# Kernel optimization log

Hardware: AMD Instinct MI355X
Metric: run time of the kernel (lower is better)

## Reference

```python
import jax, jax.numpy as jnp
from jax import lax
import numpy as np

D_MODEL = 2048
BATCH = 4
SEQ = 4096
DEPTH = 4

CTX_LEN = 256
GRID_W = 64
EPS = 1e-6
F_MIN = 1e-30
N_MOD = 6

HEAD_DIM = 128
ATTN_HEADS = 8
ATTN_KV_HEADS = 2
ATTN_GROUP = ATTN_HEADS // ATTN_KV_HEADS
ATTN_Q_BLOCK = 128
ROPE_THETA = 10000.0
ATTN_Q_W = ATTN_HEADS * HEAD_DIM
ATTN_KV_W = ATTN_KV_HEADS * HEAD_DIM

HG_HEADS = 4
HG_DK = 128
HG_DV = 128
HG_CHUNK = 16
HG_K_W = HG_HEADS * HG_DK
HG_V_W = HG_HEADS * HG_DV

SG_GROUPS = 4
SG_DIM = 128
SG_CHUNK = 128
SG_W = SG_GROUPS * SG_DIM

D_MIX = ATTN_Q_W + HG_V_W + SG_W
IN_SIZES = (ATTN_Q_W, ATTN_KV_W, ATTN_KV_W, HG_K_W, HG_K_W, HG_K_W, HG_V_W, HG_V_W, SG_W, SG_W)
IN_COLS = 5120

D_FF = 5632
CONV_W = 3


def rms_norm(x, g):
    xf = x.astype(jnp.float32)
    y = xf * lax.rsqrt(jnp.mean(xf * xf, axis=-1, keepdims=True) + EPS)
    return (y * g.astype(jnp.float32)).astype(x.dtype)


def axial_rope_tables(n_tokens):
    rows = n_tokens // GRID_W
    row = jnp.repeat(jnp.arange(rows, dtype=jnp.float32), GRID_W)
    col = jnp.tile(jnp.arange(GRID_W, dtype=jnp.float32), rows)
    n_freq = HEAD_DIM // 4
    inv = ROPE_THETA ** (-jnp.arange(n_freq, dtype=jnp.float32) / n_freq)
    ang = jnp.concatenate([row[:, None] * inv, col[:, None] * inv], axis=-1)
    return jnp.cos(ang), jnp.sin(ang)


def apply_rope(x, cos, sin):
    xf = x.astype(jnp.float32).reshape(*x.shape[:-1], HEAD_DIM // 2, 2)
    x1, x2 = xf[..., 0], xf[..., 1]
    cs, sn = cos[None, :, None, :], sin[None, :, None, :]
    out = jnp.stack([x1 * cs - x2 * sn, x1 * sn + x2 * cs], axis=-1)
    return out.reshape(x.shape).astype(x.dtype)


def gqa_softmax(q, k, v):
    s = jnp.einsum('bqkgd,bskd->bkgqs', q, k).astype(jnp.float32) * (HEAD_DIM ** -0.5)
    p = jax.nn.softmax(s, axis=-1).astype(v.dtype)
    return jnp.einsum('bkgqs,bskd->bqkgd', p, v)


def latent_attention(q, k_all, v_all):
    B, T, H, Dh = q.shape
    nb = T // ATTN_Q_BLOCK
    qb = q.reshape(B, nb, ATTN_Q_BLOCK, ATTN_KV_HEADS, ATTN_GROUP, Dh).transpose(1, 0, 2, 3, 4, 5)
    o = lax.map(lambda qblk: gqa_softmax(qblk, k_all, v_all), qb)
    return o.transpose(1, 0, 2, 3, 4, 5).reshape(B, T, H * Dh)


def context_attention(q, k, v):
    B, L, H, Dh = q.shape
    o = gqa_softmax(q.reshape(B, L, ATTN_KV_HEADS, ATTN_GROUP, Dh), k, v)
    return o.reshape(B, L, H * Dh)


def hgrn_lower_bounds(lb_param):
    p = jax.nn.softmax(lb_param.astype(jnp.float32), axis=1)
    return jnp.cumsum(p, axis=1) - p[:, :1]


def hgrn2_gates(f_raw, lb):
    z = f_raw.astype(jnp.float32)
    lb = lb.reshape(HG_HEADS, HG_DK)
    f = lb + (1.0 - lb) * jax.nn.sigmoid(z)
    log_f = jnp.log(jnp.maximum(f, F_MIN))
    k = (1.0 - lb) * jax.nn.sigmoid(-z)
    return log_f, k


def gla_chunkwise(q, k, v, log_f, s0):
    B, T, H, K = q.shape
    V = v.shape[-1]
    C = HG_CHUNK
    N = T // C
    q, k, log_f = [a.reshape(B, N, C, H, K) for a in (q, k, log_f)]
    v = v.reshape(B, N, C, H, V)
    b = jnp.cumsum(log_f, axis=2)
    tri = jnp.tril(jnp.ones((C, C), dtype=bool))[None, None, :, :, None, None]
    diff = b[:, :, :, None] - b[:, :, None, :]
    decay = jnp.where(tri, jnp.exp(jnp.where(tri, diff, 0.0)), 0.0)
    scores = jnp.einsum('bnthk,bnshk,bntshk->bnhts', q, k, decay)
    o_intra = jnp.einsum('bnhts,bnshv->bnthv', scores, v)
    b_last = b[:, :, -1]
    q_dec = q * jnp.exp(b)
    k_dec = k * jnp.exp(b_last[:, :, None] - b)

    def step(S, xs):
        qd, kd, vv, dl = xs
        o = jnp.einsum('bthk,bhkv->bthv', qd, S)
        S = S * dl[..., None] + jnp.einsum('bthk,bthv->bhkv', kd, vv)
        return S, o

    xs = tuple(jnp.moveaxis(a, 1, 0) for a in (q_dec, k_dec, v, jnp.exp(b_last)))
    s_fin, o_inter = lax.scan(step, s0, xs)
    o = o_intra + jnp.moveaxis(o_inter, 0, 1)
    return o.reshape(B, T, H, V), s_fin


def hgrn2_direction(q_l, i_l, f_l, q_c, i_c, f_c, lb):
    B = q_l.shape[0]
    s0 = jnp.zeros((B, HG_HEADS, HG_DK, HG_DV), jnp.float32)
    logf_c, k_c = hgrn2_gates(f_c, lb)
    o_c, s_ctx = gla_chunkwise(q_c, k_c, i_c, logf_c, s0)
    logf_l, k_l = hgrn2_gates(f_l, lb)
    o_l, _ = gla_chunkwise(q_l, k_l, i_l, logf_l, s_ctx)
    return o_l, o_c


def spatial_gating(u, v, norm_g, w_s, b_s):
    B, T, _ = u.shape
    N = T // SG_CHUNK
    u = jax.nn.gelu(u)
    v = rms_norm(jax.nn.gelu(v).reshape(B, T, SG_GROUPS, SG_DIM), norm_g.reshape(SG_GROUPS, SG_DIM))
    v = v.reshape(B, N, SG_CHUNK, SG_GROUPS, SG_DIM)
    mixed = jnp.einsum('gts,bnsgd->bntgd', w_s, v) + b_s.T[:, :, None]
    return u * mixed.reshape(B, T, SG_W)


def conv_ffn(h, w_up, conv_w, conv_b, w_down):
    T = h.shape[1]
    up = h @ w_up
    pad = jnp.pad(up, ((0, 0), (CONV_W // 2, CONV_W // 2), (0, 0)))
    y = conv_b + sum(pad[:, j:j + T] * conv_w[j] for j in range(CONV_W))
    gate, val = jnp.split(y, 2, axis=-1)
    return (jax.nn.silu(gate) * val) @ w_down


def token_mixers(h, hc, w_in, q_g, k_g, lb_f, lb_b, hg_g, sg_g, sg_w, sg_b, cos, sin, need_ctx):
    B, T, _ = h.shape
    L = hc.shape[1]
    splits = np.cumsum(IN_SIZES)[:-1].tolist()
    (aq, ak, av, hq, hff, hfb, hi, hgt, su, sv) = jnp.split(h @ w_in, splits, axis=-1)
    (aqc, akc, avc, hqc, hffc, hfbc, hic, hgtc, suc, svc) = jnp.split(hc @ w_in, splits, axis=-1)

    q = apply_rope(rms_norm(aq.reshape(B, T, ATTN_HEADS, HEAD_DIM), q_g), cos, sin)
    k = apply_rope(rms_norm(ak.reshape(B, T, ATTN_KV_HEADS, HEAD_DIM), k_g), cos, sin)
    v = av.reshape(B, T, ATTN_KV_HEADS, HEAD_DIM)
    kc = rms_norm(akc.reshape(B, L, ATTN_KV_HEADS, HEAD_DIM), k_g)
    vc = avc.reshape(B, L, ATTN_KV_HEADS, HEAD_DIM)
    attn = latent_attention(q, jnp.concatenate([k, kc], axis=1), jnp.concatenate([v, vc], axis=1))

    def heads(a, d):
        return a.astype(jnp.float32).reshape(a.shape[0], a.shape[1], -1, d)
    flip = lambda a: jnp.flip(a, axis=1)
    q_l, i_l = jax.nn.silu(heads(hq, HG_DK)), heads(hi, HG_DV)
    q_c, i_c = jax.nn.silu(heads(hqc, HG_DK)), heads(hic, HG_DV)
    ff_l, fb_l, ff_c, fb_c = heads(hff, HG_DK), heads(hfb, HG_DK), heads(hffc, HG_DK), heads(hfbc, HG_DK)
    o_f, oc_f = hgrn2_direction(q_l, i_l, ff_l, q_c, i_c, ff_c, lb_f)
    o_b, oc_b = hgrn2_direction(flip(q_l), flip(i_l), flip(fb_l), flip(q_c), flip(i_c), flip(fb_c), lb_b)
    hg_out = (rms_norm(o_f + flip(o_b), hg_g).reshape(B, T, HG_V_W)
              * jax.nn.silu(hgt.astype(jnp.float32))).astype(h.dtype)

    sg = spatial_gating(su, sv, sg_g, sg_w, sg_b)

    mix = jnp.concatenate([attn, hg_out, sg], axis=-1)
    if not need_ctx:
        return mix, None
    qc = rms_norm(aqc.reshape(B, L, ATTN_HEADS, HEAD_DIM), q_g)
    attn_c = context_attention(qc, kc, vc)
    hg_c = (rms_norm(oc_f + flip(oc_b), hg_g).reshape(B, L, HG_V_W)
            * jax.nn.silu(hgtc.astype(jnp.float32))).astype(hc.dtype)
    sg_c = spatial_gating(suc, svc, sg_g, sg_w, sg_b)
    mix_c = jnp.concatenate([attn_c, hg_c, sg_c], axis=-1)
    return mix, mix_c


def setup_inputs(seed: int = 0) -> dict:
    key = jax.random.key(seed)
    ks = jax.random.split(key, 24)
    nrm = lambda k, shape, s: jax.random.normal(k, shape, jnp.float32) * s
    L = DEPTH
    return {
        "x": nrm(ks[0], (BATCH, SEQ, D_MODEL), 1.0),
        "c": nrm(ks[1], (BATCH, D_MODEL), 1.0),
        "ctx": nrm(ks[2], (BATCH, CTX_LEN, D_MODEL), 1.0),
        "c_ctx": nrm(ks[3], (D_MODEL,), 1.0),
        "w_ada": nrm(ks[4], (L, D_MODEL, N_MOD * D_MODEL), 0.5 * D_MODEL ** -0.5),
        "b_ada": nrm(ks[5], (L, N_MOD * D_MODEL), 0.02),
        "norm1_g": 1.0 + nrm(ks[6], (L, D_MODEL), 0.02),
        "w_in": nrm(ks[7], (L, D_MODEL, IN_COLS), D_MODEL ** -0.5),
        "q_norm_g": 1.0 + nrm(ks[8], (L, HEAD_DIM), 0.02),
        "k_norm_g": 1.0 + nrm(ks[9], (L, HEAD_DIM), 0.02),
        "hg_lower_bounds": nrm(ks[10], (2, L, HG_K_W), 0.1),
        "hg_norm_g": 1.0 + nrm(ks[11], (L, HG_DV), 0.02),
        "sg_norm_g": 1.0 + nrm(ks[12], (L, SG_W), 0.02),
        "sg_w": nrm(ks[13], (L, SG_GROUPS, SG_CHUNK, SG_CHUNK), SG_CHUNK ** -0.5),
        "sg_b": 1.0 + nrm(ks[14], (L, SG_GROUPS, SG_CHUNK), 0.02),
        "w_out": nrm(ks[15], (L, D_MIX, D_MODEL), D_MIX ** -0.5),
        "norm2_g": 1.0 + nrm(ks[16], (L, D_MODEL), 0.02),
        "w_up": nrm(ks[17], (L, D_MODEL, 2 * D_FF), D_MODEL ** -0.5),
        "conv_w": nrm(ks[18], (L, CONV_W, 2 * D_FF), CONV_W ** -0.5),
        "conv_b": nrm(ks[19], (L, 2 * D_FF), 0.02),
        "w_down": nrm(ks[20], (L, D_FF, D_MODEL), D_FF ** -0.5),
        "final_norm_g": 1.0 + nrm(ks[21], (D_MODEL,), 0.02),
    }


def reference(x, c, ctx, c_ctx, w_ada, b_ada, norm1_g, w_in, q_norm_g, k_norm_g,
              hg_lower_bounds, hg_norm_g, sg_norm_g, sg_w, sg_b, w_out,
              norm2_g, w_up, conv_w, conv_b, w_down, final_norm_g):
    B, T, _ = x.shape
    cos, sin = axial_rope_tables(T)
    lbs = hgrn_lower_bounds(hg_lower_bounds)
    silu_c = jax.nn.silu(c)
    silu_cc = jax.nn.silu(c_ctx)
    cx = ctx
    for l in range(DEPTH):
        need_ctx = l < DEPTH - 1
        mod = (silu_c @ w_ada[l] + b_ada[l]).reshape(B, N_MOD, 1, D_MODEL)
        mod_c = (silu_cc @ w_ada[l] + b_ada[l]).reshape(N_MOD, D_MODEL)

        h = rms_norm(x, norm1_g[l]) * (1.0 + mod[:, 1]) + mod[:, 0]
        hc = rms_norm(cx, norm1_g[l]) * (1.0 + mod_c[1]) + mod_c[0]
        mix, mix_c = token_mixers(h, hc, w_in[l], q_norm_g[l], k_norm_g[l], lbs[0, l], lbs[1, l],
                                  hg_norm_g[l], sg_norm_g[l], sg_w[l], sg_b[l], cos, sin, need_ctx)
        x = x + mod[:, 2] * (mix @ w_out[l])

        h2 = rms_norm(x, norm2_g[l]) * (1.0 + mod[:, 4]) + mod[:, 3]
        x = x + mod[:, 5] * conv_ffn(h2, w_up[l], conv_w[l], conv_b[l], w_down[l])

        if need_ctx:
            cx = cx + mod_c[2] * (mix_c @ w_out[l])
            hc2 = rms_norm(cx, norm2_g[l]) * (1.0 + mod_c[4]) + mod_c[3]
            cx = cx + mod_c[5] * conv_ffn(hc2, w_up[l], conv_w[l], conv_b[l], w_down[l])
    return rms_norm(x, final_norm_g)
```

## Files before the change

kernel.hip:

```cpp
#include <hip/hip_runtime.h>
#include <cstdio>
#include <cstdint>
#ifndef MK_ONE_LAUNCH
#define MK_ONE_LAUNCH 1
#endif
namespace pg8 {
#define PG8_LAS __attribute__((address_space(3)))
typedef unsigned short bf16_t;
typedef short bf16x8 __attribute__((ext_vector_type(8)));
typedef float f32x4 __attribute__((ext_vector_type(4)));
typedef unsigned u32x4 __attribute__((ext_vector_type(4)));
constexpr int BM = 256, BK = 64, HALF = 128, HTB = HALF * BK * 2  , STAGE_BYTES = 8 * HTB, NXCD = 8, WGM = 8;

__host__ __device__ __forceinline__ int lds_byte(int r, int c) { const int st = (r >> 4) * 2 + (c >> 5), rr = r & 15, cc = c & 31, ob = rr * 64 + cc * 2; return st * 1024 + (ob ^ (((ob >> 9) & 1) << 5)); }
__host__ __device__ __forceinline__ void stage_rc(int b, int& R, int& C) { const int st = b / 1024, sb = b % 1024, swz = sb ^ (((sb >> 9) & 1) << 5); R = (st >> 1) * 16 + swz / 64; C = (st & 1) * 32 + (swz % 64) / 2; }
__host__ __device__ __forceinline__ int perm32(int rho) { const int n = rho >> 4, i = rho & 15; return 8 * (i >> 2) + 4 * n + (i & 3); }

struct Unit { int pm, pn; };
struct Gemm { const bf16_t* A; const bf16_t* Bt; int M, N, K; };

struct StaticOrder {
    int nM, nN, nwg, G, c;
    __host__ __device__ void init(int M, int N, int G_, int c_) { nM = M / BM; nN = N / BM; nwg = nM * nN; G = G_; c = c_; }
    __host__ __device__ bool next(int i, Unit& u) const {
// ... 286 lines not shown
            const unsigned tg = og / nx;
            if (og + 1u == (tg + 1u) * nx) xb_add(&bar[XB_TOPGEN], 1u);
            else XB_SPIN(xb_ld(&bar[XB_TOPGEN]) == tg, bar);
            __builtin_amdgcn_fence(__ATOMIC_ACQUIRE, "agent");
            xb_add(&bar[XB_XGEN(b.x)], 1u);
            asm volatile("s_waitcnt vmcnt(0)" ::: "memory");
        } else {
            XB_SPIN(xb_ld(&bar[XB_XGEN(b.x)]) == gen, bar);
            __builtin_amdgcn_fence(__ATOMIC_ACQUIRE, "agent");
            asm volatile("s_waitcnt vmcnt(0)" ::: "memory");
        }
    }
    __syncthreads();
}

struct TileOrder : pg8::StaticOrder {
    bool skip;
    __device__ void init2(int N, int G_, int c_, bool skip_) { skip = skip_; init(skip_ ? NB * SEQ : R, N, G_, c_); }
    __device__ bool next(int i, pg8::Unit& u) const { if (!pg8::StaticOrder::next(i, u)) return false; if (skip) u.pm += u.pm >> 4; return true; }
};
__device__ __forceinline__ unsigned cvt_pk2(float lo, float hi) { return cvtpk_rne(lo, hi); }
template <bool MAKE_H>
struct EpiResGate {
    static constexpr bool PERM = false, AFTER_DRAIN = false;
    float* X; const float* mod_l; int jg; bf16* H; const float* gs; float* rs;
    const float* xin; const float* cin;
    __device__ __forceinline__ void operator()(const pg8::f32x4 (&acc)[2][2][4][2], const pg8::Unit& u, int wr, int wc, int fr, int fq) const {
        const int b = u.pm / 17, jt = u.pm - b * 17, mrow = (jt == 16 ? 4 : b);
        const float* gp = mod_l + (size_t)mrow * NMODC + (size_t)jg * DM;
        const float* gsp = gs + (size_t)mrow * DM;
        const int col0 = u.pn * 256 + wc * 32 + 4 * fq;
        pg8::f32x4 gv[2][2];
#pragma unroll
        for (int bj = 0; bj < 2; ++bj)
#pragma unroll
            for (int n = 0; n < 2; ++n) gv[bj][n] = *(const pg8::f32x4*)(gp + col0 + bj * 128 + n * 16);
#pragma unroll
        for (int ai = 0; ai < 2; ++ai)
#pragma unroll
            for (int m = 0; m < 4; ++m) { const int row = u.pm * 256 + ai * 128 + wr * 64 + m * 16 + fr; const size_t off = (size_t)row * DM + col0; float ss = 0.f;
                const float* src = xin ? (jt == 16 ? cin + ((size_t)b * CTXL + (row - u.pm * 256)) * DM : xin + ((size_t)b * SEQ + jt * 256 + (row - u.pm * 256)) * DM) + col0 : X + off;
#pragma unroll
                for (int bj = 0; bj < 2; ++bj)
#pragma unroll
                    for (int n = 0; n < 2; ++n) { pg8::f32x4* p = (pg8::f32x4*)(X + off + bj * 128 + n * 16); const pg8::f32x4 xn = *(const pg8::f32x4*)(src + bj * 128 + n * 16) + gv[bj][n] * acc[ai][bj][m][n]; *p = xn;
                        if (MAKE_H) { ss += (xn[0] * xn[0] + xn[1] * xn[1]) + (xn[2] * xn[2] + xn[3] * xn[3]);
                            const pg8::f32x4 hv = xn * *(const pg8::f32x4*)(gsp + col0 + bj * 128 + n * 16);
                            v2u w; w.x = cvt_pk2(hv[0], hv[1]); w.y = cvt_pk2(hv[2], hv[3]); *(v2u*)(H + off + bj * 128 + n * 16) = w; } }
                if (MAKE_H) { ss += __shfl_xor(ss, 16); ss += __shfl_xor(ss, 32); if (fq == 0) unsafeAtomicAdd(rs + row, ss); }
                if (m & 1) asm volatile("" ::: "memory"); }
    }
};
struct EpiBf16N {
    static constexpr bool PERM = true, AFTER_DRAIN = false;
    bf16* O; int ldc; const float* rs; const float* sw;
    __device__ __forceinline__ void operator()(const pg8::f32x4 (&acc)[2][2][4][2], const pg8::Unit& u, int wr, int wc, int fr, int fq) const {
        const int b = u.pm / 17, jt = u.pm - b * 17, mrow = (jt == 16 ? 4 : b);
        const int row0 = u.pm * 256 + wr * 64 + fr, col0 = u.pn * 256 + wc * 32 + 8 * fq;
        const float* swp = sw + (size_t)mrow * ldc + col0;
        pg8::f32x4 bv[2][2];
#pragma unroll
        for (int bj = 0; bj < 2; ++bj)
#pragma unroll
            for (int n = 0; n < 2; ++n) bv[bj][n] = *(const pg8::f32x4*)(swp + bj * 128 + 4 * n);
#pragma unroll
        for (int ai = 0; ai < 2; ++ai)
#pragma unroll
            for (int m = 0; m < 4; ++m) { const int row = row0 + ai * 128 + m * 16; const float rstd = 1.0f / sqrtf(rs[row] * (1.f / DM) + EPS);
                bf16* rowp = O + (size_t)row * ldc + col0;
#pragma unroll
                for (int bj = 0; bj < 2; ++bj) { const pg8::f32x4 v0 = acc[ai][bj][m][0] * rstd + bv[bj][0], v1 = acc[ai][bj][m][1] * rstd + bv[bj][1];
// ... 146 lines not shown
        LAS float* red = red0 + par * (8 * 5 * 256);
        v4f acc[5];
#pragma unroll
        for (int r = 0; r < 5; ++r) acc[r] = (v4f){0.f, 0.f, 0.f, 0.f};
#pragma unroll 16
        for (int k = 0; k < 64; ++k) {
            const v4f w = *(const v4f*)(wp + (size_t)k * NMODC);
#pragma unroll
            for (int r = 0; r < 5; ++r) { const float s = sc[r * DM + kbase + k]; acc[r] += w * s; }
        }
#pragma unroll
        for (int r = 0; r < 5; ++r) *(LAS v4f*)(red + (wave * 5 + r) * 256 + 4 * lane) = acc[r];
        LDS_BAR();
        for (int o = tid; o < 1280; o += NTHR) { const int r = o >> 8, ci = o & 255; float s = (kq == 0) ? bada[l * NMODC + n0 + ci] : 0.f;
#pragma unroll
            for (int w = 0; w < 8; ++w) s += red[(w * 5 + r) * 256 + ci];
            unsafeAtomicAdd(MOD + (size_t)(l * 5 + r) * NMODC + n0 + ci, s); }
    }
    LDS_BAR();
}
template <bool SWACC>
__device__ __forceinline__ void p0_transpose_item(const float* W, int K, int N, bf16* WT, LAS float* scr, int item, int lane, float* sw, const float* sh) {
    const int nblk = N / 32, kb = item / nblk, nb = item % nblk, k0 = 64 * kb, n0 = 32 * nb;
#pragma unroll 8
    for (int i = 0; i < 32; ++i) { const int kk = 2 * i + (lane >> 5); scr[kk * 33 + (lane & 31)] = W[(size_t)(k0 + kk) * N + n0 + (lane & 31)]; }
    LDS_WAIT(); asm volatile("" ::: "memory");
    const int c = lane & 7;
#pragma unroll
    for (int j = 0; j < 4; ++j) { const int n = (lane >> 3) + 8 * j; const LAS float* s = scr + (8 * c) * 33 + n;
        v4u o; o.x = pk2(s[0 * 33], s[1 * 33]); o.y = pk2(s[2 * 33], s[3 * 33]); o.z = pk2(s[4 * 33], s[5 * 33]); o.w = pk2(s[6 * 33], s[7 * 33]);
        *(GAS v4u*)(WT + (size_t)(n0 + n) * K + k0 + 8 * c) = o; }
    if (SWACC) {
        const int n = lane & 31, kh = lane >> 5; float s5[5] = {0.f, 0.f, 0.f, 0.f, 0.f};
        const float* shp = sh + k0 + 32 * kh; const LAS float* tp = scr + (32 * kh) * 33 + n;
#pragma unroll
        for (int q = 0; q < 8; ++q) { const float w0 = tp[(4 * q) * 33], w1 = tp[(4 * q + 1) * 33], w2 = tp[(4 * q + 2) * 33], w3 = tp[(4 * q + 3) * 33];
#pragma unroll
            for (int r = 0; r < 5; ++r) { const v4f s = *(const v4f*)(shp + (size_t)r * NMODC + 4 * q); s5[r] += (s.x * w0 + s.y * w1) + (s.z * w2 + s.w * w3); } }
#pragma unroll
        for (int r = 0; r < 5; ++r) { s5[r] += __shfl_xor(s5[r], 32); if (lane < 32) unsafeAtomicAdd(sw + (size_t)r * N + n0 + n, s5[r]); }
    }
    LDS_WAIT(); asm volatile("" ::: "memory");
}
constexpr int CI_IN = (DM / 64) * (INC / 32), CI_OUT = (DM / 64) * (DM / 32), CI_UP = (DM / 64) * (UPC / 32), CI_DN = (DFF / 64) * (DM / 32);
template <int SEL>
__device__ __forceinline__ void convert_item(int l, int r, kptr_t kp, unsigned char* ws, LAS float* scr, int lane);
template <int SEL> constexpr int convert_count() { return ((SEL & 1) ? CI_IN : 0) + ((SEL & 2) ? CI_OUT : 0) + ((SEL & 4) ? CI_UP : 0) + ((SEL & 8) ? CI_DN : 0); }
__device__ __forceinline__ void norm_phase(const float* X, bf16* H, const float* g, const float* mod_l, int jshift, int jscale, bool skip_ctx, int gw, int NGW, int lane) {
// ... 193 lines not shown
    if ((s & 7) < NSC - 1) {
        float* slot = HS + (size_t)s * 16384;
#pragma unroll
        for (int kt = 0; kt < 8; ++kt)
#pragma unroll
            for (int r = 0; r < 4; ++r) slot[(16 * kt + 4 * c4 + r) * 128 + 16 * wave + l15] = acc[kt][r];
        if (wave == 0 && l15 == 0) {
#pragma unroll
            for (int kt = 0; kt < 8; ++kt) *(v4f*)(HD + (size_t)s * 128 + 16 * kt + 4 * c4) = dprod[kt];
        }
    }
    LDS_BAR();
    }
#undef PRE_LOAD
}
constexpr int HU_Q = 0, HU_K = 8192, HU_P = 16384, HU_D = 18432, HU_SLOT = 18944, HU_OT = 2 * HU_SLOT + 1024  ;
template <bool WITH_OUT>
__device__ __forceinline__ void hgrn_unit2(int chain, int sc, const unsigned char* QF, const unsigned char* KF, const unsigned char* VF, const unsigned char* PF, const float* DF,
                                           float* HS, float* HD, bf16* HO, LAS unsigned char* L, int tid, int lane, int wave) {
    static_assert(WITH_OUT, "the local-state recurrence lives in hgrn_pre now");
    const int dir = chain & 1, bh = chain >> 1, b = bh >> 2, h = bh & 3, c4 = lane >> 4, l15 = lane & 15;
    v4f acc[8];
    const size_t item0 = (size_t)chain * NCH + sc * SCH;
    v4u rqA, rkA, rpA, rdA, vfA, rqB, rkB, rpB, rdB, vfB, vf;
#define HU_LOAD(S_, it_) do { rq##S_ = *(const v4u*)(QF + (it_) * 8192 + tid * 16); rk##S_ = *(const v4u*)(KF + (it_) * 8192 + tid * 16); \
        if (tid < 128) rp##S_ = *(const v4u*)(PF + (it_) * 2048 + tid * 16); if (tid < 32) rd##S_ = *(const v4u*)((const unsigned char*)DF + (it_) * 512 + tid * 16); \
        vf##S_ = ((const v4u*)(VF + (it_) * 8192))[wave * 64 + lane]; } while (0)
#define HU_WRITE(S_, s_) do { LAS unsigned char* sl_ = L + (s_) * HU_SLOT; *(LAS v4u*)(sl_ + HU_Q + tid * 16) = rq##S_; *(LAS v4u*)(sl_ + HU_K + tid * 16) = rk##S_; \
        if (tid < 128) *(LAS v4u*)(sl_ + HU_P + tid * 16) = rp##S_; if (tid < 32) *(LAS v4u*)(sl_ + HU_D + tid * 16) = rd##S_; } while (0)
#define HU_FLUSH(step_) do { const int t_ = tid >> 4; const int row_ = hg_row(b, dir, 32 * (sc * SCH + (step_)) + t_); \
        *(v4u*)(HO + ((size_t)dir * R + row_) * 512 + h * 128 + 8 * (tid & 15)) = *(const LAS v4u*)(L + HU_OT + ((step_) & 1) * 8192 + tid * 16); } while (0)
#define HU_COMPUTE(step_) do { const LAS unsigned char* sl = L + ((step_) & 1) * HU_SLOT; \
        v4u sb[4]; \
        _Pragma("unroll") for (int ks = 0; ks < 4; ++ks) { sb[ks].x = cvtpk_hw(acc[2 * ks][0], acc[2 * ks][1]); sb[ks].y = cvtpk_hw(acc[2 * ks][2], acc[2 * ks][3]); \
            sb[ks].z = cvtpk_hw(acc[2 * ks + 1][0], acc[2 * ks + 1][1]); sb[ks].w = cvtpk_hw(acc[2 * ks + 1][2], acc[2 * ks + 1][3]); } \
        _Pragma("unroll") for (int mt = 0; mt < 2; ++mt) { \
            v4f o = (v4f){0.f, 0.f, 0.f, 0.f}; \
            _Pragma("unroll") for (int ks = 0; ks < 4; ++ks) o = mfma_bf(*(const LAS v4u*)(sl + HU_Q + ((mt * 4 + ks) * 64 + lane) * 16), sb[ks], o); \
            o = mfma_bf(*(const LAS v4u*)(sl + HU_P + (mt * 64 + lane) * 16), vf, o); \
            _Pragma("unroll") for (int r = 0; r < 4; ++r) *(LAS bf16*)(L + HU_OT + ((step_) & 1) * 8192 + ((16 * mt + 4 * c4 + r) * 128 + 16 * wave + l15) * 2) = (bf16)bf1(o[r]); } \
        _Pragma("unroll") for (int kt = 0; kt < 8; ++kt) { const v4f d = *(const LAS v4f*)(sl + HU_D + (16 * kt + 4 * c4) * 4); \
            acc[kt] = acc[kt] * d; acc[kt] = mfma_bf(*(const LAS v4u*)(sl + HU_K + (kt * 64 + lane) * 16), vf, acc[kt]); } } while (0)
    HU_LOAD(A, item0);
    HU_LOAD(B, item0 + 1);
    if (sc > 0) {
        const float* slot = HS + (size_t)(chain * NSC + sc - 1) * 16384;
#pragma unroll
        for (int kt = 0; kt < 8; ++kt)
#pragma unroll
            for (int r = 0; r < 4; ++r) acc[kt][r] = slot[(16 * kt + 4 * c4 + r) * 128 + 16 * wave + l15];
    } else {
#pragma unroll
        for (int kt = 0; kt < 8; ++kt) acc[kt] = (v4f){0.f, 0.f, 0.f, 0.f};
    }
    HU_WRITE(A, 0); vf = vfA;
    LDS_BAR();
#pragma unroll 1
    for (int step = 0; step < SCH; step += 2) {
        if (step + 2 < SCH) HU_LOAD(A, item0 + step + 2);
        if (step > 0) HU_FLUSH(step - 1);
        HU_COMPUTE(step);
        if (step + 1 < SCH) { HU_WRITE(B, 1); vf = vfB; }
        LDS_BAR();
        if (step + 1 < SCH) {
            if (step + 3 < SCH) HU_LOAD(B, item0 + step + 3);
            HU_FLUSH(step);
            HU_COMPUTE(step + 1);
            if (step + 2 < SCH) { HU_WRITE(A, 0); vf = vfA; }
            LDS_BAR();
        }
    }
    HU_FLUSH(SCH - 1);
    LDS_BAR();
#undef HU_LOAD
#undef HU_WRITE
#undef HU_COMPUTE
#undef HU_FLUSH
    (void)HD;
}
__device__ __forceinline__ void hgrn_scan(float* HS, const float* HD, int gtid, int NT) {
    for (int e = gtid; e < 32 * 4096; e += NT) {
        const int chain = e >> 12, q4 = e & 4095, k = q4 >> 5;
        v4f* p = (v4f*)(HS + (size_t)chain * NSC * 16384) + q4; const float* dp = HD + chain * NSC * 128 + k;
        v4f tmp[NSC - 1]; float dd[NSC - 1];
#pragma unroll
        for (int s = 0; s < NSC - 1; ++s) { tmp[s] = p[(size_t)s * 4096]; dd[s] = dp[s * 128]; }
        v4f st = (v4f){0.f, 0.f, 0.f, 0.f};
#pragma unroll
        for (int s = 0; s < NSC - 1; ++s) { st = st * dd[s] + tmp[s]; p[(size_t)s * 4096] = st; }
    }
}
__device__ __forceinline__ void hg_combine(const bf16* HO, const bf16* PROJ, bf16* MIX, const float* hgg, bool skip_ctx, int gw, int NGW, int lane) {
    const float g0 = hgg[2 * lane], g1 = hgg[2 * lane + 1];
#pragma unroll 1
    for (int m0 = 4 * gw; m0 < R; m0 += 4 * NGW) {
        const int b = m0 / TB, t = m0 - b * TB; if (t >= SEQ && skip_ctx) continue;
// ... 11 lines not shown
                const float o0 = bf2f(a[rr][h] & 0xffffu) + bf2f(c[rr][h] & 0xffffu), o1 = bf2f(a[rr][h] >> 16) + bf2f(c[rr][h] >> 16);
                const float rstd = __builtin_amdgcn_rsqf(wave_sum(o0 * o0 + o1 * o1) * (1.f / 128.f) + EPS);
                const float y0 = o0 * rstd * g0 * silu_f(bf2f(w2[rr][h] & 0xffffu)), y1 = o1 * rstd * g1 * silu_f(bf2f(w2[rr][h] >> 16));
                *(unsigned*)(MIX + (size_t)(m0 + rr) * DM + 1024 + h * 128 + 2 * lane) = cvtpk_rne(y0, y1);
            }
    }
}
__device__ __forceinline__ void conv_act_phase(const bf16* UP, bf16* ACT, const float* cw, const float* cb, bool skip_ctx, int gtid, int NT) {
    constexpr int NOCT = DFF / 8, NSTRIP = R / 32;
    for (int it = gtid; it < NSTRIP * NOCT; it += NT) {
        const int strip = it / NOCT, oc = it - strip * NOCT, wi = strip % (TB / 32), c0 = oc * 8;
        if (skip_ctx && wi >= SEQ / 32) continue;
        const bool seg_start = (wi == 0 || wi == SEQ / 32), seg_end = (wi == SEQ / 32 - 1 || wi == TB / 32 - 1);
        float w[2][3][8], bb[2][8];
#pragma unroll
        for (int hlf = 0; hlf < 2; ++hlf) {
#pragma unroll
            for (int jj = 0; jj < 3; ++jj) { const v4f a0 = *(const v4f*)(cw + (size_t)jj * UPC + hlf * DFF + c0), a1 = *(const v4f*)(cw + (size_t)jj * UPC + hlf * DFF + c0 + 4);
                w[hlf][jj][0] = a0.x; w[hlf][jj][1] = a0.y; w[hlf][jj][2] = a0.z; w[hlf][jj][3] = a0.w; w[hlf][jj][4] = a1.x; w[hlf][jj][5] = a1.y; w[hlf][jj][6] = a1.z; w[hlf][jj][7] = a1.w; }
            const v4f b0 = *(const v4f*)(cb + hlf * DFF + c0), b1 = *(const v4f*)(cb + hlf * DFF + c0 + 4);
            bb[hlf][0] = b0.x; bb[hlf][1] = b0.y; bb[hlf][2] = b0.z; bb[hlf][3] = b0.w; bb[hlf][4] = b1.x; bb[hlf][5] = b1.y; bb[hlf][6] = b1.z; bb[hlf][7] = b1.w;
        }
        const size_t r0 = (size_t)strip * 32;
        v4u pg = (v4u){0u, 0u, 0u, 0u}, pv = pg, cg, cvv, ng, nv;
        if (!seg_start) { pg = *(const v4u*)(UP + (r0 - 1) * UPC + c0); pv = *(const v4u*)(UP + (r0 - 1) * UPC + DFF + c0); }
        cg = *(const v4u*)(UP + r0 * UPC + c0); cvv = *(const v4u*)(UP + r0 * UPC + DFF + c0);
#pragma unroll 2
        for (int i = 0; i < 32; ++i) {
            if (i < 31 || !seg_end) { ng = *(const v4u*)(UP + (r0 + i + 1) * UPC + c0); nv = *(const v4u*)(UP + (r0 + i + 1) * UPC + DFF + c0); }
            else { ng = (v4u){0u, 0u, 0u, 0u}; nv = ng; }
            v4u o;
#pragma unroll
            for (int q = 0; q < 4; ++q) {
                float res[2];
#pragma unroll
                for (int e = 0; e < 2; ++e) {
                    const int ci = 2 * q + e;
                    const float gp = e ? bf2f(pg[q] >> 16) : bf2f(pg[q] & 0xffffu), gc = e ? bf2f(cg[q] >> 16) : bf2f(cg[q] & 0xffffu), gn = e ? bf2f(ng[q] >> 16) : bf2f(ng[q] & 0xffffu);
                    const float vp = e ? bf2f(pv[q] >> 16) : bf2f(pv[q] & 0xffffu), vc = e ? bf2f(cvv[q] >> 16) : bf2f(cvv[q] & 0xffffu), vn = e ? bf2f(nv[q] >> 16) : bf2f(nv[q] & 0xffffu);
                    const float yg = bb[0][ci] + w[0][0][ci] * gp + w[0][1][ci] * gc + w[0][2][ci] * gn;
                    const float yv = bb[1][ci] + w[1][0][ci] * vp + w[1][1][ci] * vc + w[1][2][ci] * vn;
                    res[e] = silu_f(yg) * yv;
                }
                o[q] = pk2(res[0], res[1]);
            }
            *(v4u*)(ACT + (r0 + i) * DFF + c0) = o;
            pg = cg; pv = cvv; cg = ng; cvv = nv;
        }
    }
}

__device__ __forceinline__ kptr_t kargs_fresh() { kptr_t p = (kptr_t)__builtin_amdgcn_kernarg_segment_ptr(); asm volatile("" : "+s"(p)); return p; }
#define KIN(i)  (*(const float* const AS4*)(kp + 8 * (i)))
#define KOUT()  (*(float* const AS4*)(kp + 176))
#define KWS()   (*(unsigned char* const AS4*)(kp + 184))
#define PH_BEGIN \
    int tid = threadIdx.x; asm volatile("" : "+v"(tid)); \
    const int lane = tid & 63, wave = __builtin_amdgcn_readfirstlane(tid >> 6); \
    int bx = blockIdx.x; asm volatile("" : "+s"(bx)); int G = gridDim.x; asm volatile("" : "+s"(G)); \
    const int gw = bx * NWAVES + wave, NGW = G * NWAVES, gtid = bx * NTHR + tid, NT = G * NTHR; \
    const kptr_t kp = kargs_fresh(); unsigned char* const ws = KWS(); \
    (void)lane; (void)gw; (void)NGW; (void)gtid; (void)NT; (void)ws;

template <int SEL>
__device__ __forceinline__ void convert_item(int l, int r, kptr_t kp, unsigned char* ws, LAS float* scr, int lane) {
    unsigned char* wb = ws + WS_W + (size_t)l * W_LAYER; const float* MOD = (const float*)(ws + WS_MOD) + (size_t)l * 5 * NMODC;
    if (SEL & 1) { if (r < CI_IN) { p0_transpose_item<true>(KIN(I_WIN) + (size_t)l * DM * INC, DM, INC, (bf16*)(wb + W_IN), scr, r, lane, (float*)(ws + WS_SWIN) + (size_t)l * 5 * INC, MOD + 0 * DM); return; } r -= CI_IN; }
    if (SEL & 2) { if (r < CI_OUT) { p0_transpose_item<false>(KIN(I_WOUT) + (size_t)l * DM * DM, DM, DM, (bf16*)(wb + W_OUT), scr, r, lane, nullptr, nullptr); return; } r -= CI_OUT; }
    if (SEL & 4) { if (r < CI_UP) { p0_transpose_item<true>(KIN(I_WUP) + (size_t)l * DM * UPC, DM, UPC, (bf16*)(wb + W_UP), scr, r, lane, (float*)(ws + WS_SWUP) + (size_t)l * 5 * UPC, MOD + 3 * DM); return; } r -= CI_UP; }
    if (SEL & 8) { p0_transpose_item<false>(KIN(I_WDN) + (size_t)l * DFF * DM, DFF, DM, (bf16*)(wb + W_DN), scr, r, lane, nullptr, nullptr); }
// ... 25 lines not shown
            for (int i = tid; i < 1024; i += NTHR) { const int dir = i >> 9, ci = i & 511; float v[DEPTH], mx = -3.0e38f;
#pragma unroll
                for (int l = 0; l < DEPTH; ++l) { v[l] = lbp[(dir * DEPTH + l) * 512 + ci]; mx = fmaxf(mx, v[l]); }
                float s = 0.f;
#pragma unroll
                for (int l = 0; l < DEPTH; ++l) { v[l] = expf(v[l] - mx); s += v[l]; }
                float cum = 0.f;
#pragma unroll
                for (int l = 0; l < DEPTH; ++l) { if (l > 0) cum += v[l] / s; LBS[(dir * DEPTH + l) * 512 + ci] = cum; } }
            for (int i = tid; i < 2048; i += NTHR) { const int pos = i >> 5, fi = i & 31; const float inv = powf(10000.f, -(float)fi / 32.f); const float ang = (float)pos * inv; RCOS[i] = cosf(ang); RSIN[i] = sinf(ang); }
        }
        __syncthreads();
        {
            LAS float* scr = (LAS float*)(ldsp + wave * 16384);
            for (int it = gw; it < convert_count<2 | 8>(); it += NGW) convert_item<2 | 8>(0, it, kp, ws, scr, lane);
        }
        GRID_BAR();
    }

    if (IN(1)) { PH_BEGIN
        const float* MOD = (const float*)(ws + WS_MOD);
        {
            const float* xin = KIN(I_X); const float* cin = KIN(I_CTX); bf16* H = (bf16*)(ws + WS_H); float* RS0 = (float*)(ws + WS_RS); const float* g = KIN(I_N1G);
            for (int m = gw; m < R; m += NGW) {
                const int b = m / TB, t = m - b * TB; const float* mrow = MOD + (size_t)(t >= SEQ ? 4 : b) * NMODC;
                const v4f* xr = (const v4f*)(t < SEQ ? xin + ((size_t)b * SEQ + t) * DM : cin + ((size_t)b * CTXL + (t - SEQ)) * DM) + lane; float ss = 0.f;
#pragma unroll
                for (int j = 0; j < 8; ++j) { const v4f v = xr[64 * j]; ss += (v.x * v.x + v.y * v.y) + (v.z * v.z + v.w * v.w); const int c = 4 * lane + 256 * j;
                    const v4f y = v * *(const v4f*)(g + c) * (1.f + *(const v4f*)(mrow + 1 * DM + c));
                    v2u w; w.x = pk2(y.x, y.y); w.y = pk2(y.z, y.w); *(v2u*)(H + (size_t)m * DM + c) = w; }
                ss = wave_sum(ss); if (lane == 0) RS0[m] = ss;
            } }
        {
            float* GS = (float*)(ws + WS_GS); const float* g1 = KIN(I_N1G); const float* g2 = KIN(I_N2G);
            for (int i = gtid; i < DEPTH * 2 * 5 * DM; i += NT) { const int c = i & (DM - 1), r = (i >> 11) % 5, wl = i / (5 * DM), which = wl & 1, l = wl >> 1;
                GS[i] = (which ? g2 : g1)[l * DM + c] * (1.f + MOD[(size_t)(l * 5 + r) * NMODC + (which ? 4 : 1) * DM + c]); } }
        {
            LAS float* scr = (LAS float*)(ldsp + wave * 16384);
            for (int it = gw; it < convert_count<1 | 4>(); it += NGW) convert_item<1 | 4>(0, it, kp, ws, scr, lane);
        }
        GRID_BAR();
    }

#pragma unroll 1
    for (int l = 0; l < DEPTH; ++l) {
        const int pb = 2 + 9 * l; const bool last = (l == DEPTH - 1);
#define MODL ((const float*)(ws + WS_MOD) + (size_t)l * 5 * NMODC)
#define WB   (ws + WS_W + (size_t)l * W_LAYER)
#define RSL(s_) ((float*)(ws + WS_RS) + (size_t)(s_) * R)
#define GSL(l_, which_) ((const float*)(ws + WS_GS) + (size_t)((l_) * 2 + (which_)) * 5 * DM)
        if (IN(pb + 0)) { PH_BEGIN
            pg8::Gemm g{(const bf16*)(ws + WS_H), (const bf16*)(WB + W_IN), R, INC, DM}; TileOrder S; S.init2(INC, G, bx, false);
            EpiBf16N E{(bf16*)(ws + WS_PROJ), INC, RSL(2 * l), (const float*)(ws + WS_SWIN) + (size_t)l * 5 * INC};
            pg8::gemm_phase<EpiBf16N, TileOrder, true, true>(ldsp, g, S, E);
// ... 36 lines not shown
            }
            GRID_BAR();
        }
        if (IN(pb + 6)) { PH_BEGIN
            pg8::Gemm g{(const bf16*)(ws + WS_H), (const bf16*)(WB + W_UP), R, UPC, DM}; TileOrder S; S.init2(UPC, G, bx, last);
            EpiBf16N E{(bf16*)(ws + WS_UP), UPC, RSL(2 * l + 1), (const float*)(ws + WS_SWUP) + (size_t)l * 5 * UPC};
            pg8::gemm_phase<EpiBf16N, TileOrder, true, true>(ldsp, g, S, E);
            GRID_BAR();
        }
        if (IN(pb + 7)) { PH_BEGIN conv_act_phase((const bf16*)(ws + WS_UP), (bf16*)(ws + WS_ACT), KIN(I_CW) + (size_t)l * 3 * UPC, KIN(I_CB) + (size_t)l * UPC, last, gtid, NT); GRID_BAR(); }
        if (IN(pb + 8)) { PH_BEGIN
            pg8::Gemm g{(const bf16*)(ws + WS_ACT), (const bf16*)(WB + W_DN), R, DM, DFF}; TileOrder S; S.init2(DM, G, bx, last);
            if (!last) { EpiResGate<true> E{(float*)(ws + WS_X), MODL, 5, (bf16*)(ws + WS_H), GSL(l + 1, 0), RSL(2 * l + 2), nullptr, nullptr};
                pg8::gemm_phase<EpiResGate<true>, TileOrder, true, true>(ldsp, g, S, E);
                const int nfull = (G == 256) ? 32 : 0; LAS float* scr = (LAS float*)(ldsp + wave * 16384);
                if (bx >= nfull) for (int it = (bx - nfull) * NWAVES + wave; it < convert_count<4 | 8>(); it += (G - nfull) * NWAVES) convert_item<4 | 8>(l + 1, it, kp, ws, scr, lane); }
            else { EpiResGate<false> E{(float*)(ws + WS_X), MODL, 5, nullptr, nullptr, nullptr, nullptr, nullptr};
                pg8::gemm_phase<EpiResGate<false>, TileOrder, true, true>(ldsp, g, S, E); }
            GRID_BAR();
        }
    }
    if (IN(NPHASE - 1)) { PH_BEGIN
        const float* g = KIN(I_FNG); const float* X = (const float*)(ws + WS_X); float* out = KOUT();
        for (int m = gw; m < NB * SEQ; m += NGW) {
            const int b = m >> 12, t = m & 4095;
            const v4f* xr = (const v4f*)(X + (size_t)(b * TB + t) * DM) + lane;
            v4f v[8]; float ss = 0.f;
#pragma unroll
            for (int j = 0; j < 8; ++j) { v[j] = xr[64 * j]; ss += (v[j].x * v[j].x + v[j].y * v[j].y) + (v[j].z * v[j].z + v[j].w * v[j].w); }
            const float rstd = 1.0f / sqrtf(wave_sum(ss) * (1.f / DM) + EPS);
            v4f* orow = (v4f*)(out + (size_t)m * DM) + lane;
#pragma unroll
            for (int j = 0; j < 8; ++j) orow[64 * j] = v[j] * rstd * *(const v4f*)(g + 4 * lane + 256 * j);
        }
    }
#undef IN
}

extern "C" void kernel_launch(void* const* d_in, const int* in_sizes, int n_in, void* d_out, int out_size, void* d_ws, size_t ws_size, hipStream_t stream) {
    static int grid = 0;
    if (grid == 0) {
        if (n_in != 22 || in_sizes[0] != NB * SEQ * DM || out_size != NB * SEQ * DM || ws_size < WS_END) {
            fprintf(stderr, "kernel_launch: unexpected shapes (n_in %d in0 %d out %d ws %zu, need ws >= %zu); nothing launched\n", n_in, n_in > 0 ? in_sizes[0] : -1, out_size, ws_size, (size_t)WS_END); grid = -1; return; }
        int dev = 0, cus = 0, per_cu = 0;
        if (hipGetDevice(&dev) != hipSuccess || hipDeviceGetAttribute(&cus, hipDeviceAttributeMultiprocessorCount, dev) != hipSuccess) { grid = -1; return; }
        if (hipFuncSetAttribute((const void*)mk_fwd, hipFuncAttributeMaxDynamicSharedMemorySize, LDS_BYTES) != hipSuccess) { fprintf(stderr, "kernel_launch: hipFuncSetAttribute failed\n"); grid = -1; return; }
        if (hipOccupancyMaxActiveBlocksPerMultiprocessor(&per_cu, (const void*)mk_fwd, NTHR, LDS_BYTES) != hipSuccess || per_cu < 1)
            fprintf(stderr, "kernel_launch: note: occupancy query reports %d workgroups per CU\n", per_cu);
        (void)hipGetLastError();
        grid = cus;
    }
    if (grid < 0) return;
    if (hipMemsetAsync((char*)d_ws + WS_CTL, 0, CTL_ZERO_BYTES, stream) != hipSuccess) return;
    Args a{};
    for (int i = 0; i < 22; ++i) a.in[i] = (const float*)d_in[i];
    a.out = (float*)d_out; a.ws = (unsigned char*)d_ws;
// ... 10 lines not shown
```

Baseline: 9.566 ms.

## Widen epilogue stores, deepen HGRN prefetch, batch row loads in conv and norm phases

The residual-gate GEMM epilogue now uses the permuted accumulator layout, so each lane writes 8 contiguous columns and stores the bf16 H tile as 16-byte vectors. The weight-transpose loader switches to float4 global loads. The HGRN chunk loop moves from double to quadruple register prefetch. The depthwise-conv activation loads 10 rows per 8 outputs instead of a rolling window. The initial and final RMSNorm phases process two rows per wave to get more loads in flight. Together these aim at memory-level parallelism and access width, at the cost of more register pressure and different bf16 rounding (pk2 replaced by cvtpk_rne, sqrt by rsq).

```diff
diff --git a/kernel.hip b/kernel.hip
--- a/kernel.hip
+++ b/kernel.hip
@@ -332,31 +332,34 @@
 __device__ __forceinline__ unsigned cvt_pk2(float lo, float hi) { return cvtpk_rne(lo, hi); }
 template <bool MAKE_H>
 struct EpiResGate {
-    static constexpr bool PERM = false, AFTER_DRAIN = false;
+    static constexpr bool PERM = true, AFTER_DRAIN = false;
     float* X; const float* mod_l; int jg; bf16* H; const float* gs; float* rs;
     const float* xin; const float* cin;
     __device__ __forceinline__ void operator()(const pg8::f32x4 (&acc)[2][2][4][2], const pg8::Unit& u, int wr, int wc, int fr, int fq) const {
         const int b = u.pm / 17, jt = u.pm - b * 17, mrow = (jt == 16 ? 4 : b);
         const float* gp = mod_l + (size_t)mrow * NMODC + (size_t)jg * DM;
         const float* gsp = gs + (size_t)mrow * DM;
-        const int col0 = u.pn * 256 + wc * 32 + 4 * fq;
+        const int col0 = u.pn * 256 + wc * 32 + 8 * fq;
         pg8::f32x4 gv[2][2];
 #pragma unroll
         for (int bj = 0; bj < 2; ++bj)
 #pragma unroll
-            for (int n = 0; n < 2; ++n) gv[bj][n] = *(const pg8::f32x4*)(gp + col0 + bj * 128 + n * 16);
+            for (int n = 0; n < 2; ++n) gv[bj][n] = *(const pg8::f32x4*)(gp + col0 + bj * 128 + 4 * n);
 #pragma unroll
         for (int ai = 0; ai < 2; ++ai)
 #pragma unroll
             for (int m = 0; m < 4; ++m) { const int row = u.pm * 256 + ai * 128 + wr * 64 + m * 16 + fr; const size_t off = (size_t)row * DM + col0; float ss = 0.f;
                 const float* src = xin ? (jt == 16 ? cin + ((size_t)b * CTXL + (row - u.pm * 256)) * DM : xin + ((size_t)b * SEQ + jt * 256 + (row - u.pm * 256)) * DM) + col0 : X + off;
 #pragma unroll
-                for (int bj = 0; bj < 2; ++bj)
-#pragma unroll
-                    for (int n = 0; n < 2; ++n) { pg8::f32x4* p = (pg8::f32x4*)(X + off + bj * 128 + n * 16); const pg8::f32x4 xn = *(const pg8::f32x4*)(src + bj * 128 + n * 16) + gv[bj][n] * acc[ai][bj][m][n]; *p = xn;
-                        if (MAKE_H) { ss += (xn[0] * xn[0] + xn[1] * xn[1]) + (xn[2] * xn[2] + xn[3] * xn[3]);
-                            const pg8::f32x4 hv = xn * *(const pg8::f32x4*)(gsp + col0 + bj * 128 + n * 16);
-                            v2u w; w.x = cvt_pk2(hv[0], hv[1]); w.y = cvt_pk2(hv[2], hv[3]); *(v2u*)(H + off + bj * 128 + n * 16) = w; } }
+                for (int bj = 0; bj < 2; ++bj) { pg8::f32x4 xn[2];
+#pragma unroll
+                    for (int n = 0; n < 2; ++n) { xn[n] = *(const pg8::f32x4*)(src + bj * 128 + 4 * n) + gv[bj][n] * acc[ai][bj][m][n]; *(pg8::f32x4*)(X + off + bj * 128 + 4 * n) = xn[n]; }
+                    if (MAKE_H) {
+#pragma unroll
+                        for (int n = 0; n < 2; ++n) ss += (xn[n][0] * xn[n][0] + xn[n][1] * xn[n][1]) + (xn[n][2] * xn[n][2] + xn[n][3] * xn[n][3]);
+                        const pg8::f32x4 h0 = xn[0] * *(const pg8::f32x4*)(gsp + col0 + bj * 128), h1 = xn[1] * *(const pg8::f32x4*)(gsp + col0 + bj * 128 + 4);
+                        v4u w; w.x = cvt_pk2(h0[0], h0[1]); w.y = cvt_pk2(h0[2], h0[3]); w.z = cvt_pk2(h1[0], h1[1]); w.w = cvt_pk2(h1[2], h1[3]);
+                        *(v4u*)(H + off + bj * 128) = w; } }
                 if (MAKE_H) { ss += __shfl_xor(ss, 16); ss += __shfl_xor(ss, 32); if (fq == 0) unsafeAtomicAdd(rs + row, ss); }
                 if (m & 1) asm volatile("" ::: "memory"); }
     }
@@ -549,8 +552,11 @@
 template <bool SWACC>
 __device__ __forceinline__ void p0_transpose_item(const float* W, int K, int N, bf16* WT, LAS float* scr, int item, int lane, float* sw, const float* sh) {
     const int nblk = N / 32, kb = item / nblk, nb = item % nblk, k0 = 64 * kb, n0 = 32 * nb;
-#pragma unroll 8
-    for (int i = 0; i < 32; ++i) { const int kk = 2 * i + (lane >> 5); scr[kk * 33 + (lane & 31)] = W[(size_t)(k0 + kk) * N + n0 + (lane & 31)]; }
+    {   v4f t[8];
+#pragma unroll
+        for (int i = 0; i < 8; ++i) t[i] = *(const v4f*)(W + (size_t)(k0 + 8 * i + (lane >> 3)) * N + n0 + 4 * (lane & 7));
+#pragma unroll
+        for (int i = 0; i < 8; ++i) { LAS float* d = scr + (8 * i + (lane >> 3)) * 33 + 4 * (lane & 7); d[0] = t[i].x; d[1] = t[i].y; d[2] = t[i].z; d[3] = t[i].w; } }
     LDS_WAIT(); asm volatile("" ::: "memory");
     const int c = lane & 7;
 #pragma unroll
@@ -790,7 +796,7 @@
     const int dir = chain & 1, bh = chain >> 1, b = bh >> 2, h = bh & 3, c4 = lane >> 4, l15 = lane & 15;
     v4f acc[8];
     const size_t item0 = (size_t)chain * NCH + sc * SCH;
-    v4u rqA, rkA, rpA, rdA, vfA, rqB, rkB, rpB, rdB, vfB, vf;
+    v4u rq0, rk0, rp0, rd0, vf0, rq1, rk1, rp1, rd1, vf1, rq2, rk2, rp2, rd2, vf2, rq3, rk3, rp3, rd3, vf3, vf;
 #define HU_LOAD(S_, it_) do { rq##S_ = *(const v4u*)(QF + (it_) * 8192 + tid * 16); rk##S_ = *(const v4u*)(KF + (it_) * 8192 + tid * 16); \
         if (tid < 128) rp##S_ = *(const v4u*)(PF + (it_) * 2048 + tid * 16); if (tid < 32) rd##S_ = *(const v4u*)((const unsigned char*)DF + (it_) * 512 + tid * 16); \
         vf##S_ = ((const v4u*)(VF + (it_) * 8192))[wave * 64 + lane]; } while (0)
@@ -809,8 +815,9 @@
             _Pragma("unroll") for (int r = 0; r < 4; ++r) *(LAS bf16*)(L + HU_OT + ((step_) & 1) * 8192 + ((16 * mt + 4 * c4 + r) * 128 + 16 * wave + l15) * 2) = (bf16)bf1(o[r]); } \
         _Pragma("unroll") for (int kt = 0; kt < 8; ++kt) { const v4f d = *(const LAS v4f*)(sl + HU_D + (16 * kt + 4 * c4) * 4); \
             acc[kt] = acc[kt] * d; acc[kt] = mfma_bf(*(const LAS v4u*)(sl + HU_K + (kt * 64 + lane) * 16), vf, acc[kt]); } } while (0)
-    HU_LOAD(A, item0);
-    HU_LOAD(B, item0 + 1);
+    HU_LOAD(0, item0);
+    HU_LOAD(1, item0 + 1);
+    HU_LOAD(2, item0 + 2);
     if (sc > 0) {
         const float* slot = HS + (size_t)(chain * NSC + sc - 1) * 16384;
 #pragma unroll
@@ -821,25 +828,15 @@
 #pragma unroll
         for (int kt = 0; kt < 8; ++kt) acc[kt] = (v4f){0.f, 0.f, 0.f, 0.f};
     }
-    HU_WRITE(A, 0); vf = vfA;
+    HU_WRITE(0, 0); vf = vf0;
     LDS_BAR();
+#define HU_STEP(s_, SL_, SW_) do { if ((s_) < SCH) { if ((s_) + 3 < SCH) HU_LOAD(SL_, item0 + (s_) + 3); if ((s_) > 0) HU_FLUSH((s_) - 1); HU_COMPUTE(s_); \
+        if ((s_) + 1 < SCH) { HU_WRITE(SW_, ((s_) + 1) & 1); vf = vf##SW_; } LDS_BAR(); } } while (0)
 #pragma unroll 1
-    for (int step = 0; step < SCH; step += 2) {
-        if (step + 2 < SCH) HU_LOAD(A, item0 + step + 2);
-        if (step > 0) HU_FLUSH(step - 1);
-        HU_COMPUTE(step);
-        if (step + 1 < SCH) { HU_WRITE(B, 1); vf = vfB; }
-        LDS_BAR();
-        if (step + 1 < SCH) {
-            if (step + 3 < SCH) HU_LOAD(B, item0 + step + 3);
-            HU_FLUSH(step);
-            HU_COMPUTE(step + 1);
-            if (step + 2 < SCH) { HU_WRITE(A, 0); vf = vfA; }
-            LDS_BAR();
-        }
-    }
+    for (int step = 0; step < SCH; step += 4) { HU_STEP(step, 3, 1); HU_STEP(step + 1, 0, 2); HU_STEP(step + 2, 1, 3); HU_STEP(step + 3, 2, 0); }
     HU_FLUSH(SCH - 1);
     LDS_BAR();
+#undef HU_STEP
 #undef HU_LOAD
 #undef HU_WRITE
 #undef HU_COMPUTE
@@ -897,30 +894,34 @@
             bb[hlf][0] = b0.x; bb[hlf][1] = b0.y; bb[hlf][2] = b0.z; bb[hlf][3] = b0.w; bb[hlf][4] = b1.x; bb[hlf][5] = b1.y; bb[hlf][6] = b1.z; bb[hlf][7] = b1.w;
         }
         const size_t r0 = (size_t)strip * 32;
-        v4u pg = (v4u){0u, 0u, 0u, 0u}, pv = pg, cg, cvv, ng, nv;
-        if (!seg_start) { pg = *(const v4u*)(UP + (r0 - 1) * UPC + c0); pv = *(const v4u*)(UP + (r0 - 1) * UPC + DFF + c0); }
-        cg = *(const v4u*)(UP + r0 * UPC + c0); cvv = *(const v4u*)(UP + r0 * UPC + DFF + c0);
-#pragma unroll 2
-        for (int i = 0; i < 32; ++i) {
-            if (i < 31 || !seg_end) { ng = *(const v4u*)(UP + (r0 + i + 1) * UPC + c0); nv = *(const v4u*)(UP + (r0 + i + 1) * UPC + DFF + c0); }
-            else { ng = (v4u){0u, 0u, 0u, 0u}; nv = ng; }
-            v4u o;
-#pragma unroll
-            for (int q = 0; q < 4; ++q) {
-                float res[2];
-#pragma unroll
-                for (int e = 0; e < 2; ++e) {
-                    const int ci = 2 * q + e;
-                    const float gp = e ? bf2f(pg[q] >> 16) : bf2f(pg[q] & 0xffffu), gc = e ? bf2f(cg[q] >> 16) : bf2f(cg[q] & 0xffffu), gn = e ? bf2f(ng[q] >> 16) : bf2f(ng[q] & 0xffffu);
-                    const float vp = e ? bf2f(pv[q] >> 16) : bf2f(pv[q] & 0xffffu), vc = e ? bf2f(cvv[q] >> 16) : bf2f(cvv[q] & 0xffffu), vn = e ? bf2f(nv[q] >> 16) : bf2f(nv[q] & 0xffffu);
-                    const float yg = bb[0][ci] + w[0][0][ci] * gp + w[0][1][ci] * gc + w[0][2][ci] * gn;
-                    const float yv = bb[1][ci] + w[1][0][ci] * vp + w[1][1][ci] * vc + w[1][2][ci] * vn;
-                    res[e] = silu_f(yg) * yv;
+#pragma unroll 1
+        for (int sb = 0; sb < 4; ++sb) {
+            v4u gr[10], vr[10];
+#pragma unroll
+            for (int j = 0; j < 10; ++j) {
+                const bool zero = (j == 0 && sb == 0 && seg_start) || (j == 9 && sb == 3 && seg_end);
+                if (!zero) { const size_t rr = r0 + 8 * sb + j - 1; gr[j] = *(const v4u*)(UP + rr * UPC + c0); vr[j] = *(const v4u*)(UP + rr * UPC + DFF + c0); }
+                else { gr[j] = (v4u){0u, 0u, 0u, 0u}; vr[j] = gr[j]; }
+            }
+#pragma unroll
+            for (int i = 0; i < 8; ++i) {
+                v4u o;
+#pragma unroll
+                for (int q = 0; q < 4; ++q) {
+                    float res[2];
+#pragma unroll
+                    for (int e = 0; e < 2; ++e) {
+                        const int ci = 2 * q + e;
+                        const float gp = e ? bf2f(gr[i][q] >> 16) : bf2f(gr[i][q] & 0xffffu), gc = e ? bf2f(gr[i + 1][q] >> 16) : bf2f(gr[i + 1][q] & 0xffffu), gn = e ? bf2f(gr[i + 2][q] >> 16) : bf2f(gr[i + 2][q] & 0xffffu);
+                        const float vp = e ? bf2f(vr[i][q] >> 16) : bf2f(vr[i][q] & 0xffffu), vc = e ? bf2f(vr[i + 1][q] >> 16) : bf2f(vr[i + 1][q] & 0xffffu), vn = e ? bf2f(vr[i + 2][q] >> 16) : bf2f(vr[i + 2][q] & 0xffffu);
+                        const float yg = bb[0][ci] + w[0][0][ci] * gp + w[0][1][ci] * gc + w[0][2][ci] * gn;
+                        const float yv = bb[1][ci] + w[1][0][ci] * vp + w[1][1][ci] * vc + w[1][2][ci] * vn;
+                        res[e] = silu_f(yg) * yv;
+                    }
+                    o[q] = cvtpk_rne(res[0], res[1]);
                 }
-                o[q] = pk2(res[0], res[1]);
+                *(v4u*)(ACT + (r0 + 8 * sb + i) * DFF + c0) = o;
             }
-            *(v4u*)(ACT + (r0 + i) * DFF + c0) = o;
-            pg = cg; pv = cvv; cg = ng; cvv = nv;
         }
     }
 }
@@ -992,14 +993,20 @@
         const float* MOD = (const float*)(ws + WS_MOD);
         {
             const float* xin = KIN(I_X); const float* cin = KIN(I_CTX); bf16* H = (bf16*)(ws + WS_H); float* RS0 = (float*)(ws + WS_RS); const float* g = KIN(I_N1G);
-            for (int m = gw; m < R; m += NGW) {
-                const int b = m / TB, t = m - b * TB; const float* mrow = MOD + (size_t)(t >= SEQ ? 4 : b) * NMODC;
-                const v4f* xr = (const v4f*)(t < SEQ ? xin + ((size_t)b * SEQ + t) * DM : cin + ((size_t)b * CTXL + (t - SEQ)) * DM) + lane; float ss = 0.f;
-#pragma unroll
-                for (int j = 0; j < 8; ++j) { const v4f v = xr[64 * j]; ss += (v.x * v.x + v.y * v.y) + (v.z * v.z + v.w * v.w); const int c = 4 * lane + 256 * j;
-                    const v4f y = v * *(const v4f*)(g + c) * (1.f + *(const v4f*)(mrow + 1 * DM + c));
-                    v2u w; w.x = pk2(y.x, y.y); w.y = pk2(y.z, y.w); *(v2u*)(H + (size_t)m * DM + c) = w; }
-                ss = wave_sum(ss); if (lane == 0) RS0[m] = ss;
+            for (int m0 = 2 * gw; m0 < R; m0 += 2 * NGW) {
+                v4f v[2][8];
+#pragma unroll
+                for (int rr = 0; rr < 2; ++rr) { const int m = m0 + rr, b = m / TB, t = m - b * TB;
+                    const v4f* xr = (const v4f*)(t < SEQ ? xin + ((size_t)b * SEQ + t) * DM : cin + ((size_t)b * CTXL + (t - SEQ)) * DM) + lane;
+#pragma unroll
+                    for (int j = 0; j < 8; ++j) v[rr][j] = xr[64 * j]; }
+#pragma unroll
+                for (int rr = 0; rr < 2; ++rr) { const int m = m0 + rr, b = m / TB, t = m - b * TB; const float* mrow = MOD + (size_t)(t >= SEQ ? 4 : b) * NMODC; float ss = 0.f;
+#pragma unroll
+                    for (int j = 0; j < 8; ++j) { const v4f x = v[rr][j]; ss += (x.x * x.x + x.y * x.y) + (x.z * x.z + x.w * x.w); const int c = 4 * lane + 256 * j;
+                        const v4f y = x * *(const v4f*)(g + c) * (1.f + *(const v4f*)(mrow + 1 * DM + c));
+                        v2u w; w.x = cvtpk_rne(y.x, y.y); w.y = cvtpk_rne(y.z, y.w); *(v2u*)(H + (size_t)m * DM + c) = w; }
+                    ss = wave_sum(ss); if (lane == 0) RS0[m] = ss; }
             } }
         {
             float* GS = (float*)(ws + WS_GS); const float* g1 = KIN(I_N1G); const float* g2 = KIN(I_N2G);
@@ -1082,16 +1089,20 @@
     }
     if (IN(NPHASE - 1)) { PH_BEGIN
         const float* g = KIN(I_FNG); const float* X = (const float*)(ws + WS_X); float* out = KOUT();
-        for (int m = gw; m < NB * SEQ; m += NGW) {
-            const int b = m >> 12, t = m & 4095;
-            const v4f* xr = (const v4f*)(X + (size_t)(b * TB + t) * DM) + lane;
-            v4f v[8]; float ss = 0.f;
-#pragma unroll
-            for (int j = 0; j < 8; ++j) { v[j] = xr[64 * j]; ss += (v[j].x * v[j].x + v[j].y * v[j].y) + (v[j].z * v[j].z + v[j].w * v[j].w); }
-            const float rstd = 1.0f / sqrtf(wave_sum(ss) * (1.f / DM) + EPS);
-            v4f* orow = (v4f*)(out + (size_t)m * DM) + lane;
-#pragma unroll
-            for (int j = 0; j < 8; ++j) orow[64 * j] = v[j] * rstd * *(const v4f*)(g + 4 * lane + 256 * j);
+        for (int m0 = 2 * gw; m0 < NB * SEQ; m0 += 2 * NGW) {
+            v4f v[2][8];
+#pragma unroll
+            for (int rr = 0; rr < 2; ++rr) { const int m = m0 + rr, b = m >> 12, t = m & 4095; const v4f* xr = (const v4f*)(X + (size_t)(b * TB + t) * DM) + lane;
+#pragma unroll
+                for (int j = 0; j < 8; ++j) v[rr][j] = xr[64 * j]; }
+#pragma unroll
+            for (int rr = 0; rr < 2; ++rr) { float ss = 0.f;
+#pragma unroll
+                for (int j = 0; j < 8; ++j) ss += (v[rr][j].x * v[rr][j].x + v[rr][j].y * v[rr][j].y) + (v[rr][j].z * v[rr][j].z + v[rr][j].w * v[rr][j].w);
+                const float rstd = __builtin_amdgcn_rsqf(wave_sum(ss) * (1.f / DM) + EPS);
+                v4f* orow = (v4f*)(out + (size_t)(m0 + rr) * DM) + lane;
+#pragma unroll
+                for (int j = 0; j < 8; ++j) orow[64 * j] = v[rr][j] * rstd * *(const v4f*)(g + 4 * lane + 256 * j); }
         }
     }
 #undef IN
```

After: 9.430 ms. Within noise of the previous version (-1.4%).
